# Kernel optimization log

Hardware: AMD Instinct MI355X
Metric: run time of the kernel (lower is better)

The kernel has to match this reference:

```python
import jax, jax.numpy as jnp
from jax import lax
import numpy as np

D_MODEL = 1024
BATCH = 16
SEQ = 256
DEPTH = 4
DEC_BATCH = 2
DEC_SEQ = 2048
PAST_LEN = 256

GRID_W = 64
EPS = 1e-6
NEG_INF = -1e30
NA_HEADS = 8
NA_HEAD_DIM = 64
NA_WIDTH = NA_HEADS * NA_HEAD_DIM
NA_WIN_H = 8
NA_WIN_W = 16
NA_BAND_W = 2 * NA_WIN_W
LRU_WIDTH = 512
LRU_BLOCKS = 8
LRU_BLOCK = LRU_WIDTH // LRU_BLOCKS
LRU_CONV = 4
LRU_C = 8.0
CONV_WIDTH = 512
CONV_K = 3
SPLIT_SIZES = (NA_WIDTH,) * 4 + (LRU_WIDTH,) * 2 + (CONV_WIDTH,) * 4 + (D_MODEL,) * 3
IN_COLS = sum(SPLIT_SIZES)
SPLIT_IDX = tuple(np.cumsum(SPLIT_SIZES)[:-1].tolist())


def _rmsnorm(x, g):
    x32 = x.astype(jnp.float32)
    y = x32 * lax.rsqrt(jnp.mean(x32 * x32, axis=-1, keepdims=True) + EPS)
    return y.astype(x.dtype) * g


def _dwconv(x, w, left, right):
    K = w.shape[0]
    L = x.shape[1]
    xp = jnp.pad(x, ((0, 0), (left, right), (0, 0)))
    y = w[0] * xp[:, 0:L]
    for j in range(1, K):
        y = y + w[j] * xp[:, j:j + L]
    return y


def _lin_combine(e1, e2):
    a1, b1 = e1
    a2, b2 = e2
    return a1 * a2, a2 * b1 + b2


def _rglru(u, wa, ba, wx, bx, lam, h0, reverse):
    bsz, L, W = u.shape
    ub = u.reshape(bsz, L, LRU_BLOCKS, LRU_BLOCK)
    r = jax.nn.sigmoid(jnp.einsum('blnj,njk->blnk', ub, wa).reshape(bsz, L, W) + ba)
    i = jax.nn.sigmoid(jnp.einsum('blnj,njk->blnk', ub, wx).reshape(bsz, L, W) + bx)
    log_a = (-LRU_C * r.astype(jnp.float32)) * jax.nn.softplus(-lam.astype(jnp.float32))
    a = jnp.exp(log_a)
    b = jnp.sqrt(-jnp.expm1(2.0 * log_a)) * (i * u).astype(jnp.float32)
    a_cum, h = lax.associative_scan(_lin_combine, (a, b), axis=1, reverse=reverse)
    if h0 is not None:
        h = h + a_cum * h0.astype(jnp.float32)[:, None, :]
    h_last = h[:, 0] if reverse else h[:, -1]
    return h.astype(u.dtype), h_last.astype(u.dtype)


def _context_attention(q, k, v):
    s = jnp.einsum('bqhd,bkhd->bhqk', q, k).astype(jnp.float32) * (NA_HEAD_DIM ** -0.5)
    p = jax.nn.softmax(s, axis=-1).astype(v.dtype)
    o = jnp.einsum('bhqk,bkhd->bqhd', p, v)
    return o.reshape(q.shape[0], q.shape[1], NA_WIDTH)


def _neighbourhood_attention(q, k, v, ctx_k, ctx_v, rpb):
    bsz, L, H, Dh = q.shape
    rows = L // GRID_W
    kh = min(NA_WIN_H, rows)
    kw, kb = NA_WIN_W, NA_BAND_W
    ncb = GRID_W // kw
    r = np.arange(rows)
    row_idx = np.clip(r - kh // 2, 0, rows - kh)[:, None] + np.arange(kh)[None, :]
    win_start = np.clip(np.arange(GRID_W) - kw // 2, 0, GRID_W - kw)
    q_col = (np.arange(ncb) * kw)[:, None] + np.arange(kw)[None, :]
    band_idx = np.clip(np.arange(ncb) * kw - kw // 2, 0, GRID_W - kb)[:, None] + np.arange(kb)[None, :]
    qs = win_start[q_col][:, :, None]
    col_valid = (band_idx[:, None, :] >= qs) & (band_idx[:, None, :] < qs + kw)
    row_off = row_idx - r[:, None] + NA_WIN_H - 1
    col_off = np.clip(band_idx[:, None, :] - q_col[:, :, None], 1 - kw, kw - 1) + kw - 1
    bias = rpb[:, row_off[:, None, None, :, None], col_off[None, :, :, None, :]].astype(jnp.float32)
    bias = jnp.where(col_valid[None, None, :, :, None, :], bias, NEG_INF)
    bias = jnp.transpose(bias, (1, 2, 0, 3, 4, 5)).reshape(rows, ncb, H, kw, kh * kb)
    ri = row_idx[:, None, :, None]
    ci = band_idx[None, :, None, :]
    k_band = k.reshape(bsz, rows, GRID_W, H, Dh)[:, ri, ci]
    v_band = v.reshape(bsz, rows, GRID_W, H, Dh)[:, ri, ci]
    q_blk = q.reshape(bsz, rows, ncb, kw, H, Dh)
    scale = Dh ** -0.5
    s_loc = jnp.einsum('brnqhd,brnikhd->brnhqik', q_blk, k_band).reshape(bsz, rows, ncb, H, kw, kh * kb)
    s_ctx = jnp.einsum('brnqhd,bchd->brnhqc', q_blk, ctx_k)
    s = jnp.concatenate([s_loc.astype(jnp.float32) * scale + bias,
                         s_ctx.astype(jnp.float32) * scale], axis=-1)
    p = jax.nn.softmax(s, axis=-1).astype(v.dtype)
    p_loc = p[..., :kh * kb].reshape(bsz, rows, ncb, H, kw, kh, kb)
    p_ctx = p[..., kh * kb:]
    o = (jnp.einsum('brnhqik,brnikhd->brnqhd', p_loc, v_band)
         + jnp.einsum('brnhqc,bchd->brnqhd', p_ctx, ctx_v))
    return o.reshape(bsz, L, H * Dh)


def _layer(x, cond, norm_g, w_mod, b_mod, w_in, na_rpb, lru_conv_w, lru_conv_b,
           lru_wa, lru_ba, lru_wx, lru_bx, lru_lam, conv_w, w_br_na, w_br_lru,
           w_br_conv, w_out, ctx_k=None, ctx_v=None, ctx_h=None):
    bsz, L, _ = x.shape
    shift, scale, gate = jnp.split(jax.nn.silu(cond) @ w_mod + b_mod, 3, axis=-1)
    xm = _rmsnorm(x, norm_g) * (1.0 + scale[:, None]) + shift[:, None]
    (q, k, v, g_na, u, g_lru, c_b, c_c, c_h, g_conv,
     m_na, m_lru, m_conv) = jnp.split(xm @ w_in, SPLIT_IDX, axis=-1)
    heads = (bsz, L, NA_HEADS, NA_HEAD_DIM)
    q, k, v = q.reshape(heads), k.reshape(heads), v.reshape(heads)
    is_ctx = ctx_k is None
    if is_ctx:
        o_na = _context_attention(q, k, v)
        h0_f, h0_b = None, None
    else:
        o_na = _neighbourhood_attention(q, k, v, ctx_k, ctx_v, na_rpb)
        h0_f, h0_b = ctx_h[:, 0], ctx_h[:, 1]
    u_f = _dwconv(u, lru_conv_w[0], LRU_CONV - 1, 0) + lru_conv_b[0]
    u_b = _dwconv(u, lru_conv_w[1], 0, LRU_CONV - 1) + lru_conv_b[1]
    h_f, hT_f = _rglru(u_f, lru_wa[0], lru_ba[0], lru_wx[0], lru_bx[0], lru_lam[0], h0_f, False)
    h_b, hT_b = _rglru(u_b, lru_wa[1], lru_ba[1], lru_wx[1], lru_bx[1], lru_lam[1], h0_b, True)
    o_conv = c_b * _dwconv(c_c * c_h, conv_w, CONV_K // 2, CONV_K - 1 - CONV_K // 2)
    merged = (jax.nn.sigmoid(m_na) * ((o_na * jax.nn.silu(g_na)) @ w_br_na)
              + jax.nn.sigmoid(m_lru) * (((h_f + h_b) * jax.nn.silu(g_lru)) @ w_br_lru)
              + jax.nn.sigmoid(m_conv) * ((o_conv * jax.nn.silu(g_conv)) @ w_br_conv))
    x = x + gate[:, None] * (merged @ w_out)
    if is_ctx:
        return x, k, v, jnp.stack([hT_f, hT_b], axis=1)
    return x


def setup_inputs(seed: int = 0) -> dict:
    key = jax.random.key(seed)
    ks = jax.random.split(key, 26)

    def nrm(i, shape, s):
        return jax.random.normal(ks[i], shape, jnp.float32) * s

    d = D_MODEL
    u = jax.random.uniform(ks[25], (DEPTH, 2, LRU_WIDTH), jnp.float32, 0.9, 0.999)
    a0 = u ** (1.0 / LRU_C)
    return {
        'x_prompt': nrm(0, (BATCH, SEQ, d), 1.0),
        'x_sample': nrm(1, (DEC_BATCH, DEC_SEQ, d), 1.0),
        'cache_k': nrm(2, (DEC_BATCH, DEPTH, PAST_LEN, NA_HEADS, NA_HEAD_DIM), 1.0),
        'cache_v': nrm(3, (DEC_BATCH, DEPTH, PAST_LEN, NA_HEADS, NA_HEAD_DIM), 1.0),
        'state_lru': nrm(4, (DEC_BATCH, DEPTH, 2, LRU_WIDTH), 0.5),
        'c': nrm(5, (DEC_BATCH, d), 1.0),
        'c_ctx': nrm(6, (d,), 1.0),
        'norm_g': 1.0 + nrm(7, (DEPTH, d), 0.02),
        'w_mod': nrm(8, (DEPTH, d, 3 * d), 0.5 * d ** -0.5),
        'b_mod': nrm(9, (DEPTH, 3 * d), 0.01),
        'w_in': nrm(10, (DEPTH, d, IN_COLS), d ** -0.5),
        'na_rpb': nrm(11, (DEPTH, NA_HEADS, 2 * NA_WIN_H - 1, 2 * NA_WIN_W - 1), 0.1),
        'lru_conv_w': nrm(12, (DEPTH, 2, LRU_CONV, LRU_WIDTH), LRU_CONV ** -0.5),
        'lru_conv_b': nrm(13, (DEPTH, 2, LRU_WIDTH), 0.01),
        'lru_wa': nrm(14, (DEPTH, 2, LRU_BLOCKS, LRU_BLOCK, LRU_BLOCK), LRU_BLOCK ** -0.5),
        'lru_ba': nrm(15, (DEPTH, 2, LRU_WIDTH), 0.01),
        'lru_wx': nrm(16, (DEPTH, 2, LRU_BLOCKS, LRU_BLOCK, LRU_BLOCK), LRU_BLOCK ** -0.5),
        'lru_bx': nrm(17, (DEPTH, 2, LRU_WIDTH), 0.01),
        'lru_lam': jnp.log(a0) - jnp.log1p(-a0),
        'conv_w': nrm(18, (DEPTH, CONV_K, CONV_WIDTH), CONV_K ** -0.5),
        'w_br_na': nrm(19, (DEPTH, NA_WIDTH, d), NA_WIDTH ** -0.5),
        'w_br_lru': nrm(20, (DEPTH, LRU_WIDTH, d), LRU_WIDTH ** -0.5),
        'w_br_conv': nrm(21, (DEPTH, CONV_WIDTH, d), CONV_WIDTH ** -0.5),
        'w_out': nrm(22, (DEPTH, d, d), d ** -0.5),
        'final_g': 1.0 + nrm(23, (d,), 0.02),
    }


def reference(x_prompt, x_sample, cache_k, cache_v, state_lru, c, c_ctx, norm_g, w_mod, b_mod,
              w_in, na_rpb, lru_conv_w, lru_conv_b, lru_wa, lru_ba, lru_wx, lru_bx, lru_lam,
              conv_w, w_br_na, w_br_lru, w_br_conv, w_out, final_g):
    xp, xs = x_prompt, x_sample
    cond_ctx = c_ctx[None, :]
    new_k, new_v, new_h = [], [], []
    for l in range(DEPTH):
        lw = (norm_g[l], w_mod[l], b_mod[l], w_in[l], na_rpb[l], lru_conv_w[l], lru_conv_b[l],
              lru_wa[l], lru_ba[l], lru_wx[l], lru_bx[l], lru_lam[l], conv_w[l],
              w_br_na[l], w_br_lru[l], w_br_conv[l], w_out[l])
        xp, k_l, v_l, h_l = _layer(xp, cond_ctx, *lw)
        new_k.append(k_l)
        new_v.append(v_l)
        new_h.append(h_l)
        xs = _layer(xs, c, *lw, cache_k[:, l], cache_v[:, l], state_lru[:, l])
    y_prompt = _rmsnorm(xp, final_g)
    y_sample = _rmsnorm(xs, final_g)
    new_cache_k = jnp.stack(new_k, axis=1)
    new_cache_v = jnp.stack(new_v, axis=1)
    new_state_lru = jnp.stack(new_h, axis=1)
    return (y_prompt, y_sample, new_cache_k, new_cache_v, new_state_lru)
```

## Files before the change

kernel.hip:

```cpp
#include <hip/hip_runtime.h>
#include <hip/hip_cooperative_groups.h>
#include <cstdio>
#include <cstring>
namespace cg = cooperative_groups;

typedef unsigned short u16;
using bf16x8 = __attribute__((ext_vector_type(8))) short;
using f32x4 = __attribute__((ext_vector_type(4))) float;
using u32x4 = __attribute__((ext_vector_type(4))) unsigned;

#define NTHREADS 512
#define SMEM_BYTES 131072
#define DYN_LDS (SMEM_BYTES + 64)

struct Params {
  const float *x_prompt, *x_sample, *cache_k, *cache_v, *state_lru, *c, *c_ctx, *norm_g, *w_mod, *b_mod,
      *w_in, *na_rpb, *lru_conv_w, *lru_conv_b, *lru_wa, *lru_ba, *lru_wx, *lru_bx, *lru_lam, *conv_w,
      *w_br_na, *w_br_lru, *w_br_conv, *w_out, *final_g;
  float* out;
  u16 *wt_in, *wt_br, *wt_out, *wgT, *ckb, *cvT, *xm, *P, *Vt, *Ana, *Alru, *Aconv, *merged, *hloc, *acum;
  float *mod, *xbuf, *Atot, *Htot, *sp8;
  unsigned* bar;
  int phase_lo, phase_hi;
};

__device__ __forceinline__ int otid() { int t = threadIdx.x & 255; asm volatile("" : "+v"(t)); return t; }
__device__ __forceinline__ int otid512() { int t = threadIdx.x; asm volatile("" : "+v"(t)); return t; }
__device__ __forceinline__ int vbid() { return blockIdx.x * 2 + __builtin_amdgcn_readfirstlane((int)(threadIdx.x >> 8)); }
#define NVB ((int)gridDim.x * 2)
__device__ __forceinline__ unsigned f2bf(float f) {
  unsigned u = __float_as_uint(f);
  u += 0x7fffu + ((u >> 16) & 1u);
  return u >> 16;
}
__device__ __forceinline__ float bf2f(unsigned h) { return __uint_as_float(h << 16); }
__device__ __forceinline__ unsigned pack2(float a, float b) { return f2bf(a) | (f2bf(b) << 16); }
__device__ __forceinline__ float sigm(float x) { return __builtin_amdgcn_rcpf(1.f + __expf(-x)); }
__device__ __forceinline__ float silu(float x) { return x * __builtin_amdgcn_rcpf(1.f + __expf(-x)); }
__device__ __forceinline__ float lo16(unsigned w) { return __uint_as_float(w << 16); }
__device__ __forceinline__ float hi16(unsigned w) { return __uint_as_float(w & 0xffff0000u); }

__device__ void transpose_unit(const float* __restrict__ src, int N, u16* __restrict__ dst, int K, int k0, int n0,
                               float* sm) {
  const int tid = otid();
#pragma unroll
  for (int i = 0; i < 4; ++i) {
    int r = (tid >> 4) + i * 16, c4 = (tid & 15) * 4;
    float4 v = *(const float4*)(src + (size_t)(k0 + r) * N + n0 + c4);
    sm[r * 65 + c4 + 0] = v.x; sm[r * 65 + c4 + 1] = v.y; sm[r * 65 + c4 + 2] = v.z; sm[r * 65 + c4 + 3] = v.w;
  }
  __syncthreads();
  const int n = tid >> 2, kq = (tid & 3) * 16;
  unsigned w[8];
#pragma unroll
  for (int kk = 0; kk < 8; ++kk) w[kk] = pack2(sm[(kq + 2 * kk) * 65 + n], sm[(kq + 2 * kk + 1) * 65 + n]);
  uint4* d = (uint4*)(dst + (size_t)(n0 + n) * K + k0 + kq);
  d[0] = make_uint4(w[0], w[1], w[2], w[3]);
  d[1] = make_uint4(w[4], w[5], w[6], w[7]);
  __syncthreads();
}

__device__ void phase0(const Params& p, char* smem) {
  float* sm = (float*)smem;
  const int tid = otid();
  const int NU = 384 + 8192 + 1536 + 1024 + 512 + 512 + 128 + 2048;
  for (int u = vbid(); u < NU; u += NVB) {
    int v = u;
    if (v < 384) {
      int l = v / 96, cgp = v % 96;
      int c = cgp * 32 + (tid & 31), kg = tid >> 5;
      float a0 = 0.f, a1 = 0.f, a2 = 0.f;
      const float* w = p.w_mod + (size_t)l * 1024 * 3072 + c;
      for (int k = kg * 128; k < kg * 128 + 128; ++k) {
        float wv = w[(size_t)k * 3072];
        a0 += silu(p.c_ctx[k]) * wv; a1 += silu(p.c[k]) * wv; a2 += silu(p.c[1024 + k]) * wv;
      }
      sm[(kg * 3 + 0) * 32 + (tid & 31)] = a0;
      sm[(kg * 3 + 1) * 32 + (tid & 31)] = a1;
      sm[(kg * 3 + 2) * 32 + (tid & 31)] = a2;
      __syncthreads();
      if (tid < 96) {
        int cond = tid >> 5, cc = tid & 31;
        float s = p.b_mod[l * 3072 + cgp * 32 + cc];
#pragma unroll
        for (int g = 0; g < 8; ++g) s += sm[(g * 3 + cond) * 32 + cc];
        p.mod[(size_t)(l * 3 + cond) * 3072 + cgp * 32 + cc] = s;
      }
      __syncthreads();
      continue;
    }
    v -= 384;
    if (v < 8192) {
      int l = v >> 11, r = v & 2047, kt = r >> 7, nt = r & 127;
      transpose_unit(p.w_in + (size_t)l * 1024 * 8192, 8192, p.wt_in + (size_t)l * 8192 * 1024, 1024, kt * 64, nt * 64, sm);
      continue;
    }
    v -= 8192;
    if (v < 1536) {
      int l = v / 384, r = v % 384, br = r >> 7, q = r & 127, kt = q >> 4, nt = q & 15;
      u16* dst = p.wt_br + (size_t)(l * 3 + br) * 1024 * 512;
      if (br == 0) transpose_unit(p.w_br_na + (size_t)l * 512 * 1024, 1024, dst, 512, kt * 64, nt * 64, sm);
      else if (br == 1) transpose_unit(p.w_br_lru + (size_t)l * 512 * 1024, 1024, dst, 512, kt * 64, nt * 64, sm);
      else transpose_unit(p.w_br_conv + (size_t)l * 512 * 1024, 1024, dst, 512, kt * 64, nt * 64, sm);
      continue;
    }
    v -= 1536;
    if (v < 1024) {
      int l = v >> 8, r = v & 255, kt = r >> 4, nt = r & 15;
      transpose_unit(p.w_out + (size_t)l * 1024 * 1024, 1024, p.wt_out + (size_t)l * 1024 * 1024, 1024, kt * 64, nt * 64, sm);
      continue;
    }
    v -= 1024;
    if (v < 512) {
      size_t idx = ((size_t)v * 256 + tid) * 8;
      float4 a = *(const float4*)(p.cache_k + idx), b = *(const float4*)(p.cache_k + idx + 4);
      *(uint4*)(p.ckb + idx) = make_uint4(pack2(a.x, a.y), pack2(a.z, a.w), pack2(b.x, b.y), pack2(b.z, b.w));
      continue;
    }
    v -= 512;
    if (v < 512) {
      int g = v * 256 + tid;
      int d = g & 63, h = (g >> 6) & 7, kg = (g >> 9) & 31, bl = g >> 14;
      float f[8];
#pragma unroll
      for (int j = 0; j < 8; ++j) f[j] = p.cache_v[((size_t)(bl * 256 + kg * 8 + j) * 8 + h) * 64 + d];
      *(uint4*)(p.cvT + ((size_t)(bl * 8 + h) * 64 + d) * 256 + kg * 8) =
          make_uint4(pack2(f[0], f[1]), pack2(f[2], f[3]), pack2(f[4], f[5]), pack2(f[6], f[7]));
      continue;
    }
    v -= 512;
    if (v >= 128) {
      v -= 128;
      const size_t o = ((size_t)(v & 1023) * 256 + tid) * 16;
      if (v < 1024) {
#pragma unroll
        for (int i = 0; i < 4; ++i) *(float4*)(p.xbuf + o + i * 4) = *(const float4*)(p.x_prompt + o + i * 4);
      } else {
#pragma unroll
        for (int i = 0; i < 4; ++i) *(float4*)(p.xbuf + 4194304 + o + i * 4) = *(const float4*)(p.x_sample + o + i * 4);
      }
      continue;
    }
    {
      int blk = v & 7, gate = (v >> 3) & 1, dir = (v >> 4) & 1, l = v >> 5;
      if (v == 0) {
        for (int i = tid; i < 4096; i += 256) p.sp8[i] = 8.f * log1pf(expf(-p.lru_lam[i]));
      }
      const size_t so = (size_t)((l * 2 + dir) * 8 + blk) * 4096;
      u16* dst = p.wgT + (size_t)v * 4096;
      for (int idx = tid; idx < 4096; idx += 256) {
        int k = idx >> 6, j = idx & 63;
        float wv;
        if (gate) wv = p.lru_wx[so + j * 64 + k]; else wv = p.lru_wa[so + j * 64 + k];
        dst[idx] = (u16)f2bf(wv);
      }
    }
  }
}

__device__ __forceinline__ const float* xrow(const Params& p, int l, int t) {
  return p.xbuf + (size_t)t * 1024;
}
__device__ __forceinline__ float wave_sum(float v) {
#pragma unroll
  for (int o = 32; o >= 1; o >>= 1) v += __shfl_xor(v, o);
  return v;
}

__device__ void phaseN(const Params& p, int l) {
  const int lane = otid() & 63, wave = otid() >> 6;
  const float* g = p.norm_g + l * 1024;
  for (int t = vbid() * 4 + wave; t < 8192; t += NVB * 4) {
    const float* x = xrow(p, l, t);
    float4 v[4];
    float ss = 0.f;
#pragma unroll
    for (int i = 0; i < 4; ++i) {
      v[i] = *(const float4*)(x + i * 256 + lane * 4);
      ss += v[i].x * v[i].x + v[i].y * v[i].y + v[i].z * v[i].z + v[i].w * v[i].w;
    }
    ss = wave_sum(ss);
    float rstd = rsqrtf(ss * (1.f / 1024.f) + 1e-6f);
    int cid = t < 4096 ? 0 : 1 + ((t - 4096) >> 11);
    const float* md = p.mod + (size_t)(l * 3 + cid) * 3072;
#pragma unroll
    for (int i = 0; i < 4; ++i) {
      int c = i * 256 + lane * 4;
      float4 gg = *(const float4*)(g + c), sh = *(const float4*)(md + c), sc = *(const float4*)(md + 1024 + c);
      float y0 = v[i].x * rstd * gg.x * (1.f + sc.x) + sh.x;
      float y1 = v[i].y * rstd * gg.y * (1.f + sc.y) + sh.y;
      float y2 = v[i].z * rstd * gg.z * (1.f + sc.z) + sh.z;
      float y3 = v[i].w * rstd * gg.w * (1.f + sc.w) + sh.w;
      *(uint2*)(p.xm + (size_t)t * 1024 + c) = make_uint2(pack2(y0, y1), pack2(y2, y3));
    }
  }
}

__device__ void phaseF(const Params& p) {
  const int lane = otid() & 63, wave = otid() >> 6;
  for (int t = vbid() * 4 + wave; t < 8192; t += NVB * 4) {
    const float* x = p.xbuf + (size_t)t * 1024;
    float4 v[4];
    float ss = 0.f;
#pragma unroll
    for (int i = 0; i < 4; ++i) {
      v[i] = *(const float4*)(x + i * 256 + lane * 4);
      ss += v[i].x * v[i].x + v[i].y * v[i].y + v[i].z * v[i].z + v[i].w * v[i].w;
    }
    ss = wave_sum(ss);
    float rstd = rsqrtf(ss * (1.f / 1024.f) + 1e-6f);
#pragma unroll
    for (int i = 0; i < 4; ++i) {
      int c = i * 256 + lane * 4;
      float4 gg = *(const float4*)(p.final_g + c);
      *(float4*)(p.out + (size_t)t * 1024 + c) =
          make_float4(v[i].x * rstd * gg.x, v[i].y * rstd * gg.y, v[i].z * rstd * gg.z, v[i].w * rstd * gg.w);
    }
  }
}

__device__ __forceinline__ int perm64(int r) { return (r & 0x43) | ((r & 0x30) >> 2) | ((r & 0x0c) << 2); }

template <int MI, int NJ, int WM, int WN, bool SWAP, bool PERM_A, bool PERM_B>
__device__ __forceinline__ void gemm_mainloop(const u16* __restrict__ A, int lda, const u16* __restrict__ B, int ldb,
                                              int K, f32x4 (&acc)[MI][NJ], char* smem) {
  constexpr int AR = WM * MI * 16, BR = WN * NJ * 16;
  constexpr int A_BYTES = AR * 128, STAGE = (AR + BR) * 128;
  const int tid = otid512(), lane = tid & 63, wave = tid >> 6;
  const int wm = wave / WN, wn = wave % WN, fr = lane & 15, fq = lane >> 4;
  const int lr = tid >> 3, lc = (tid & 7) ^ ((lr >> 1) & 7);
  const u16* ag = A + (size_t)(PERM_A ? perm64(lr) : lr) * lda + lc * 8;
  const u16* bg = B + (size_t)(PERM_B ? perm64(lr) : lr) * ldb + lc * 8;
  char* sA = smem + tid * 16;
  char* sB = smem + A_BYTES + tid * 16;
#define GLDS(gp, lp) __builtin_amdgcn_global_load_lds((const unsigned*)(gp), (unsigned*)(lp), 16, 0, 0)
#pragma unroll
  for (int i = 0; i < AR / 64; ++i) GLDS(ag + (size_t)i * 64 * lda, sA + i * 8192);
#pragma unroll
  for (int i = 0; i < BR / 64; ++i) GLDS(bg + (size_t)i * 64 * ldb, sB + i * 8192);
  asm volatile("s_waitcnt vmcnt(0)" ::: "memory");
  __syncthreads();
  const int swz_r = (fr >> 1) & 7;
  const int aoff = (wm * MI * 16 + fr) * 128, boff = A_BYTES + (wn * NJ * 16 + fr) * 128;
  const int nk = K >> 6;
  for (int kt = 0; kt < nk; ++kt) {
    const int cur = kt & 1;
    if (kt + 1 < nk) {
#pragma unroll
      for (int i = 0; i < AR / 64; ++i) GLDS(ag + (size_t)i * 64 * lda + (kt + 1) * 64, sA + (cur ^ 1) * STAGE + i * 8192);
#pragma unroll
      for (int i = 0; i < BR / 64; ++i) GLDS(bg + (size_t)i * 64 * ldb + (kt + 1) * 64, sB + (cur ^ 1) * STAGE + i * 8192);
    }
    const char* cA = smem + cur * STAGE + aoff;
    const char* cB = smem + cur * STAGE + boff;
#pragma unroll
    for (int ks = 0; ks < 2; ++ks) {
      bf16x8 af[MI], bfr[NJ];
      const int ch = ((ks * 4 + fq) ^ swz_r) << 4;
#pragma unroll
      for (int j = 0; j < NJ; ++j) bfr[j] = *(const bf16x8*)(cB + j * 2048 + ch);
#pragma unroll
      for (int i = 0; i < MI; ++i) af[i] = *(const bf16x8*)(cA + i * 2048 + ch);
#pragma unroll
      for (int i = 0; i < MI; ++i)
#pragma unroll
        for (int j = 0; j < NJ; ++j) {
          if (SWAP) acc[i][j] = __builtin_amdgcn_mfma_f32_16x16x32_bf16(bfr[j], af[i], acc[i][j], 0, 0, 0);
          else acc[i][j] = __builtin_amdgcn_mfma_f32_16x16x32_bf16(af[i], bfr[j], acc[i][j], 0, 0, 0);
        }
    }
    asm volatile("s_waitcnt vmcnt(0)" ::: "memory");
    __syncthreads();
  }
#undef GLDS
}

template <int MI, int NJ>
__device__ __forceinline__ void zero_acc(f32x4 (&acc)[MI][NJ]) {
#pragma unroll
  for (int i = 0; i < MI; ++i)
#pragma unroll
    for (int j = 0; j < NJ; ++j) acc[i][j] = f32x4{0.f, 0.f, 0.f, 0.f};
}

__device__ void phaseA(const Params& p, int l, char* smem) {
  const int tid = otid512(), lane = tid & 63, wave = tid >> 6;
  const int wm = wave >> 2, wn = wave & 3, fr = lane & 15, fq = lane >> 4;
  const u16* W = p.wt_in + (size_t)l * 8192 * 1024;
  float* newk = p.out + 8388608;
  float* newv = p.out + 16777216;
  for (int id = blockIdx.x; id < 1024; id += gridDim.x) {
    const int xcd = id & 7, j_ = id >> 3;
    const int mt = xcd * 4 + (j_ & 3), nt = (j_ >> 5) * 8 + ((j_ >> 2) & 7);
    const int m0 = mt * 256, n0 = nt * 256;
    f32x4 acc[8][4];
    zero_acc<8, 4>(acc);
    const u16* A = p.xm + (size_t)m0 * 1024;
    const u16* B = W + (size_t)n0 * 1024;
    if (n0 >= 1024 && n0 < 1536) {
      gemm_mainloop<8, 4, 2, 4, false, true, false>(A, 1024, B, 1024, 1024, acc, smem);
#pragma unroll
      for (int g = 0; g < 2; ++g)
#pragma unroll
        for (int j = 0; j < 4; ++j) {
          const int tok0 = m0 + wm * 128 + g * 64 + fq * 16;
          const int vc = n0 + wn * 64 + j * 16 + fr - 1024;
          uint4 w0 = make_uint4(pack2(acc[g * 4 + 0][j][0], acc[g * 4 + 0][j][1]), pack2(acc[g * 4 + 0][j][2], acc[g * 4 + 0][j][3]),
                                pack2(acc[g * 4 + 1][j][0], acc[g * 4 + 1][j][1]), pack2(acc[g * 4 + 1][j][2], acc[g * 4 + 1][j][3]));
          uint4 w1 = make_uint4(pack2(acc[g * 4 + 2][j][0], acc[g * 4 + 2][j][1]), pack2(acc[g * 4 + 2][j][2], acc[g * 4 + 2][j][3]),
                                pack2(acc[g * 4 + 3][j][0], acc[g * 4 + 3][j][1]), pack2(acc[g * 4 + 3][j][2], acc[g * 4 + 3][j][3]));
          *(uint4*)(p.Vt + (size_t)vc * 8192 + tok0) = w0;
          *(uint4*)(p.Vt + (size_t)vc * 8192 + tok0 + 8) = w1;
          if (tok0 < 4096) {
#pragma unroll
            for (int i4 = 0; i4 < 4; ++i4)
#pragma unroll
              for (int jj = 0; jj < 4; ++jj) {
                const int t = tok0 + i4 * 4 + jj;
                newv[((size_t)((t >> 8) * 4 + l) * 256 + (t & 255)) * 512 + vc] = acc[g * 4 + i4][j][jj];
              }
          }
        }
    } else {
      gemm_mainloop<8, 4, 2, 4, true, false, true>(A, 1024, B, 1024, 1024, acc, smem);
      const bool isK = (n0 >= 512 && n0 < 1024);
#pragma unroll
      for (int i = 0; i < 8; ++i) {
        const int t = m0 + wm * 128 + i * 16 + fr;
        const int col = n0 + wn * 64 + fq * 16;
        uint4 w0 = make_uint4(pack2(acc[i][0][0], acc[i][0][1]), pack2(acc[i][0][2], acc[i][0][3]),
                              pack2(acc[i][1][0], acc[i][1][1]), pack2(acc[i][1][2], acc[i][1][3]));
        uint4 w1 = make_uint4(pack2(acc[i][2][0], acc[i][2][1]), pack2(acc[i][2][2], acc[i][2][3]),
                              pack2(acc[i][3][0], acc[i][3][1]), pack2(acc[i][3][2], acc[i][3][3]));
        *(uint4*)(p.P + (size_t)t * 8192 + col) = w0;
        *(uint4*)(p.P + (size_t)t * 8192 + col + 8) = w1;
        if (isK && t < 4096) {
          float* dst = newk + ((size_t)((t >> 8) * 4 + l) * 256 + (t & 255)) * 512 + (col - 512);
#pragma unroll
          for (int j = 0; j < 4; ++j) *(float4*)(dst + j * 4) = make_float4(acc[i][j][0], acc[i][j][1], acc[i][j][2], acc[i][j][3]);
        }
      }
    }
  }
}

__device__ __forceinline__ bf16x8 ld16(const u16* ptr) { return *(const bf16x8*)ptr; }

__device__ void attn_unit(const Params& p, int l, int unit, char* smem) {
  const int lane = otid() & 63, fr = lane & 15, fq = lane >> 4;
  const bool lat = unit >= 2048;
  int b, h, qtok0, r = 0, n = 0, row0 = 0, band0 = 0;
  if (!lat) {
    b = unit >> 7; h = (unit >> 4) & 7;
    qtok0 = b * 256 + (unit & 15) * 16;
  } else {
    int u = unit - 2048;
    b = u >> 10; r = (u >> 5) & 31; n = (u >> 3) & 3; h = u & 7;
    qtok0 = 4096 + b * 2048 + r * 64 + n * 16;
    row0 = min(max(r - 4, 0), 24);
    band0 = min(max(16 * n - 8, 0), 32);
  }
  const u16* qp = p.P + (size_t)(qtok0 + fr) * 8192 + h * 64 + fq * 8;
  const bf16x8 q0 = ld16(qp), q1 = ld16(qp + 32);
  f32x4 o[4];
#pragma unroll
  for (int dt = 0; dt < 4; ++dt) o[dt] = f32x4{0.f, 0.f, 0.f, 0.f};
  float m = -1e30f, lsum = 0.f;
  float* rpb = (float*)(smem + 57344 + __builtin_amdgcn_readfirstlane(otid() >> 6) * 2048);
  if (lat) {
    const float* rg = p.na_rpb + (size_t)(l * 8 + h) * 15 * 31;
#pragma unroll
    for (int i = 0; i < 8; ++i) {
      const int idx = lane + 64 * i;
      if (idx < 465) rpb[idx] = rg[idx];
    }
    asm volatile("s_waitcnt vmcnt(0) lgkmcnt(0)" ::: "memory");
  }
  const int qc = 16 * n + fr;
  const int wst = min(max(qc - 8, 0), 48);
  const int nchunks = lat ? 8 : 4;
  const u16 *kb, *vb;
  int kstride, kslab, vstride, vslab;
#define CHUNK_PTRS(c)                                                                                          \
  if (!lat) {                                                                                                  \
    const size_t key0 = (size_t)b * 256 + (c) * 64;                                                            \
    kb = p.P + key0 * 8192 + 512 + h * 64; kstride = 8192; kslab = 32 * 8192;                                  \
    vb = p.Vt + (size_t)(h * 64) * 8192 + key0; vstride = 8192; vslab = 32;                                    \
  } else if ((c) < 4) {                                                                                        \
    const size_t tok = 4096 + (size_t)b * 2048 + (row0 + (c) * 2) * 64 + band0;                                \
    kb = p.P + tok * 8192 + 512 + h * 64; kstride = 8192; kslab = 64 * 8192;                                   \
    vb = p.Vt + (size_t)(h * 64) * 8192 + tok; vstride = 8192; vslab = 64;                                     \
  } else {                                                                                                     \
    kb = p.ckb + ((size_t)(b * 4 + l) * 256 + ((c) - 4) * 64) * 512 + h * 64; kstride = 512; kslab = 32 * 512; \
    vb = p.cvT + (size_t)((b * 4 + l) * 8 + h) * 64 * 256 + ((c) - 4) * 64; vstride = 256; vslab = 32;         \
  }
  bf16x8 kf[8];
  CHUNK_PTRS(0);
#pragma unroll
  for (int mt = 0; mt < 4; ++mt) {
    const u16* kp = kb + (size_t)(mt >> 1) * kslab + (size_t)((fr >> 2) * 8 + (mt & 1) * 4 + (fr & 3)) * kstride + fq * 8;
    kf[2 * mt] = ld16(kp); kf[2 * mt + 1] = ld16(kp + 32);
  }
#pragma unroll 1
  for (int c = 0; c < nchunks; ++c) {
    const bool local = lat && c < 4;
    bf16x8 vf[8];
#pragma unroll
    for (int sl = 0; sl < 2; ++sl)
#pragma unroll
      for (int dt = 0; dt < 4; ++dt) vf[sl * 4 + dt] = ld16(vb + sl * vslab + (size_t)(dt * 16 + fr) * vstride + fq * 8);
    float bs[16];
    if (local) {
#pragma unroll
      for (int mt = 0; mt < 4; ++mt) {
        const int row_off = row0 + c * 2 + (mt >> 1) - r + 7;
#pragma unroll
        for (int jj = 0; jj < 4; ++jj) {
          const int kc = band0 + fq * 8 + (mt & 1) * 4 + jj;
          const int col_off = min(max(kc - qc, -15), 15) + 15;
          bs[mt * 4 + jj] = rpb[row_off * 31 + col_off];
        }
      }
    } else {
#pragma unroll
      for (int e = 0; e < 16; ++e) bs[e] = 0.f;
    }
    __builtin_amdgcn_sched_barrier(0);
    f32x4 s[4];
#pragma unroll
    for (int mt = 0; mt < 4; ++mt) {
      f32x4 z = f32x4{0.f, 0.f, 0.f, 0.f};
      z = __builtin_amdgcn_mfma_f32_16x16x32_bf16(kf[2 * mt], q0, z, 0, 0, 0);
      s[mt] = __builtin_amdgcn_mfma_f32_16x16x32_bf16(kf[2 * mt + 1], q1, z, 0, 0, 0);
    }
    __builtin_amdgcn_sched_barrier(0);
    if (c + 1 < nchunks) {
      CHUNK_PTRS(c + 1);
#pragma unroll
      for (int mt = 0; mt < 4; ++mt) {
        const u16* kp = kb + (size_t)(mt >> 1) * kslab + (size_t)((fr >> 2) * 8 + (mt & 1) * 4 + (fr & 3)) * kstride + fq * 8;
        kf[2 * mt] = ld16(kp); kf[2 * mt + 1] = ld16(kp + 32);
      }
    }
    __builtin_amdgcn_sched_barrier(0);
    float cmax = -1e30f;
#pragma unroll
    for (int mt = 0; mt < 4; ++mt)
#pragma unroll
      for (int jj = 0; jj < 4; ++jj) {
        float v = s[mt][jj] * 0.125f + bs[mt * 4 + jj];
        const int kc = band0 + fq * 8 + (mt & 1) * 4 + jj;
        const bool valid = !local || ((kc >= wst) && (kc < wst + 16));
        v = valid ? v : -1e30f;
        s[mt][jj] = v;
        cmax = fmaxf(cmax, v);
      }
    cmax = fmaxf(cmax, __shfl_xor(cmax, 16));
    cmax = fmaxf(cmax, __shfl_xor(cmax, 32));
    const float mnew = fmaxf(m, cmax);
    const float alpha = __expf(m - mnew);
    m = mnew;
    lsum *= alpha;
#pragma unroll
    for (int dt = 0; dt < 4; ++dt) o[dt] *= alpha;
#pragma unroll
    for (int mt = 0; mt < 4; ++mt)
#pragma unroll
      for (int jj = 0; jj < 4; ++jj) {
        float pv = __expf(s[mt][jj] - m);
        lsum += pv;
        s[mt][jj] = pv;
      }
#pragma unroll
    for (int sl = 0; sl < 2; ++sl) {
      u32x4 pw = {pack2(s[2 * sl][0], s[2 * sl][1]), pack2(s[2 * sl][2], s[2 * sl][3]),
                  pack2(s[2 * sl + 1][0], s[2 * sl + 1][1]), pack2(s[2 * sl + 1][2], s[2 * sl + 1][3])};
      bf16x8 pb = __builtin_bit_cast(bf16x8, pw);
// ... 147 lines not shown

__device__ void phaseB(const Params& p, int l, char* smem, int mode = 0) {
  const int wave = __builtin_amdgcn_readfirstlane(otid() >> 6);
  for (int it = vbid(); it < 3072; it += NVB) {
    if (it < 1024) { if (mode != 2) attn_unit(p, l, it * 4 + wave, smem); }
    else if (mode != 1) lru_unit(p, l, it - 1024, smem);
  }
}

__device__ __forceinline__ void unpack8(uint4 v, float (&f)[8]) {
  f[0] = lo16(v.x); f[1] = hi16(v.x); f[2] = lo16(v.y); f[3] = hi16(v.y);
  f[4] = lo16(v.z); f[5] = hi16(v.z); f[6] = lo16(v.w); f[7] = hi16(v.w);
}
__device__ void phaseB2(const Params& p, int l, char* smem) {
  const int tid = otid();
  float* scar = (float*)smem;
  float* new_state = p.out + 25165824;
  for (int u = vbid(); u < 512; u += NVB) {
    const int cs = u >> 2, quarter = u & 3;
    int first, c, nch, b, seq_lo, seq_hi;
    const bool lat = cs >= 64;
    if (!lat) { b = cs >> 2; c = cs & 3; nch = 4; first = b * 4; seq_lo = b * 256; seq_hi = seq_lo + 256; }
    else { b = (cs - 64) >> 5; c = (cs - 64) & 31; nch = 32; first = 64 + b * 32; seq_lo = 4096 + b * 2048; seq_hi = seq_lo + 2048; }
    {
      const int dir = tid >> 7, ch = quarter * 128 + (tid & 127);
      float carry = lat ? p.state_lru[(size_t)((b * 4 + l) * 2 + dir) * 512 + ch] : 0.f;
      const int nprev = dir ? (nch - 1 - c) : c;
      const int start = dir ? (nch - 1) : 0, step = dir ? -1 : 1;
      if (!lat) {
        float A_[3], H_[3];
#pragma unroll
        for (int s = 0; s < 3; ++s) {
          const int cc = min(max(start + step * s, 0), 3);
          const size_t ix = (size_t)((first + cc) * 2 + dir) * 512 + ch;
          A_[s] = p.Atot[ix]; H_[s] = p.Htot[ix];
        }
#pragma unroll
        for (int s = 0; s < 3; ++s) if (s < nprev) carry = A_[s] * carry + H_[s];
        const bool last = dir ? (c == 0) : (c == 3);
        if (last) {
          const size_t ix = (size_t)(cs * 2 + dir) * 512 + ch;
          new_state[(size_t)((b * 4 + l) * 2 + dir) * 512 + ch] = p.Atot[ix] * carry + p.Htot[ix];
        }
      } else {
        float A_[31], H_[31];
#pragma unroll
        for (int s = 0; s < 31; ++s) {
          const int cc = min(max(start + step * s, 0), 31);
          const size_t ix = (size_t)((first + cc) * 2 + dir) * 512 + ch;
          A_[s] = p.Atot[ix]; H_[s] = p.Htot[ix];
        }
#pragma unroll
        for (int s = 0; s < 31; ++s) if (s < nprev) carry = A_[s] * carry + H_[s];
      }
      scar[tid] = carry;
    }
    __syncthreads();
    {
      const int c8 = tid & 15, ch0 = quarter * 128 + c8 * 8;
      float cf[8], cb[8], w0[8], w1[8], w2[8];
#pragma unroll
      for (int e = 0; e < 8; ++e) {
        cf[e] = scar[c8 * 8 + e]; cb[e] = scar[128 + c8 * 8 + e];
        w0[e] = p.conv_w[(l * 3 + 0) * 512 + ch0 + e]; w1[e] = p.conv_w[(l * 3 + 1) * 512 + ch0 + e];
        w2[e] = p.conv_w[(l * 3 + 2) * 512 + ch0 + e];
      }
#pragma unroll 2
      for (int i = 0; i < 4; ++i) {
        const int t = cs * 64 + (tid >> 4) + i * 16;
        const u16* pr = p.P + (size_t)t * 8192 + ch0;
        const uint4 z4 = make_uint4(0u, 0u, 0u, 0u);
        uint4 hf4 = *(const uint4*)(p.hloc + (size_t)t * 512 + ch0), af4 = *(const uint4*)(p.acum + (size_t)t * 512 + ch0);
        uint4 hb4 = *(const uint4*)(p.hloc + ((size_t)8192 + t) * 512 + ch0), ab4 = *(const uint4*)(p.acum + ((size_t)8192 + t) * 512 + ch0);
        uint4 gl4 = *(const uint4*)(pr + 2560), cb4 = *(const uint4*)(pr + 3072), gc4 = *(const uint4*)(pr + 4608);
        uint4 cc1 = *(const uint4*)(pr + 3584), chh1 = *(const uint4*)(pr + 4096);
        uint4 cc0 = z4, chh0 = z4, cc2 = z4, chh2 = z4;
        if (t - 1 >= seq_lo) { cc0 = *(const uint4*)(pr - 8192 + 3584); chh0 = *(const uint4*)(pr - 8192 + 4096); }
        if (t + 1 < seq_hi) { cc2 = *(const uint4*)(pr + 8192 + 3584); chh2 = *(const uint4*)(pr + 8192 + 4096); }
        float hf[8], af[8], hb[8], ab[8], gl[8], cbv[8], gc[8], a0[8], b0[8], a1[8], b1[8], a2[8], b2[8], ol[8], oc[8];
        unpack8(hf4, hf); unpack8(af4, af); unpack8(hb4, hb); unpack8(ab4, ab); unpack8(gl4, gl); unpack8(cb4, cbv); unpack8(gc4, gc);
        unpack8(cc0, a0); unpack8(chh0, b0); unpack8(cc1, a1); unpack8(chh1, b1); unpack8(cc2, a2); unpack8(chh2, b2);
#pragma unroll
        for (int e = 0; e < 8; ++e) {
          float h = (hf[e] + af[e] * cf[e]) + (hb[e] + ab[e] * cb[e]);
          ol[e] = h * silu(gl[e]);
          float conv = w0[e] * (a0[e] * b0[e]) + w1[e] * (a1[e] * b1[e]) + w2[e] * (a2[e] * b2[e]);
          oc[e] = cbv[e] * conv * silu(gc[e]);
        }
        *(uint4*)(p.Alru + (size_t)t * 512 + ch0) = make_uint4(pack2(ol[0], ol[1]), pack2(ol[2], ol[3]), pack2(ol[4], ol[5]), pack2(ol[6], ol[7]));
        *(uint4*)(p.Aconv + (size_t)t * 512 + ch0) = make_uint4(pack2(oc[0], oc[1]), pack2(oc[2], oc[3]), pack2(oc[4], oc[5]), pack2(oc[6], oc[7]));
      }
    }
    __syncthreads();
  }
}

__device__ void phaseC1(const Params& p, int l, char* smem) {
  const int tid = otid512(), lane = tid & 63, wave = tid >> 6;
  const int wm = wave >> 1, wn = wave & 1, fr = lane & 15, fq = lane >> 4;
  for (int id = blockIdx.x; id < 256; id += gridDim.x) {
    const int xcd = id & 7, j_ = id >> 3;
    const int mt = xcd * 4 + (j_ >> 3), nt = j_ & 7;
    const int m0 = mt * 256, n0 = nt * 128;
    f32x4 tot[4][4];
    zero_acc<4, 4>(tot);
#pragma unroll 1
    for (int br = 0; br < 3; ++br) {
      f32x4 acc[4][4];
      zero_acc<4, 4>(acc);
      const u16* A = p.Ana + (size_t)br * 8192 * 512 + (size_t)m0 * 512;
      const u16* B = p.wt_br + (size_t)(l * 3 + br) * 1024 * 512 + (size_t)n0 * 512;
      gemm_mainloop<4, 4, 4, 2, true, false, true>(A, 512, B, 512, 512, acc, smem);
#pragma unroll
      for (int i = 0; i < 4; ++i) {
        const int t = m0 + wm * 64 + i * 16 + fr;
        const int col = n0 + wn * 64 + fq * 16;
        const u16* gp = p.P + (size_t)t * 8192 + 5120 + br * 1024 + col;
        uint4 g0 = *(const uint4*)gp, g1 = *(const uint4*)(gp + 8);
        tot[i][0][0] += sigm(lo16(g0.x)) * acc[i][0][0]; tot[i][0][1] += sigm(hi16(g0.x)) * acc[i][0][1];
        tot[i][0][2] += sigm(lo16(g0.y)) * acc[i][0][2]; tot[i][0][3] += sigm(hi16(g0.y)) * acc[i][0][3];
        tot[i][1][0] += sigm(lo16(g0.z)) * acc[i][1][0]; tot[i][1][1] += sigm(hi16(g0.z)) * acc[i][1][1];
        tot[i][1][2] += sigm(lo16(g0.w)) * acc[i][1][2]; tot[i][1][3] += sigm(hi16(g0.w)) * acc[i][1][3];
        tot[i][2][0] += sigm(lo16(g1.x)) * acc[i][2][0]; tot[i][2][1] += sigm(hi16(g1.x)) * acc[i][2][1];
        tot[i][2][2] += sigm(lo16(g1.y)) * acc[i][2][2]; tot[i][2][3] += sigm(hi16(g1.y)) * acc[i][2][3];
        tot[i][3][0] += sigm(lo16(g1.z)) * acc[i][3][0]; tot[i][3][1] += sigm(hi16(g1.z)) * acc[i][3][1];
        tot[i][3][2] += sigm(lo16(g1.w)) * acc[i][3][2]; tot[i][3][3] += sigm(hi16(g1.w)) * acc[i][3][3];
      }
    }
#pragma unroll
    for (int i = 0; i < 4; ++i) {
      const int t = m0 + wm * 64 + i * 16 + fr;
      const int col = n0 + wn * 64 + fq * 16;
      uint4 w0 = make_uint4(pack2(tot[i][0][0], tot[i][0][1]), pack2(tot[i][0][2], tot[i][0][3]),
                            pack2(tot[i][1][0], tot[i][1][1]), pack2(tot[i][1][2], tot[i][1][3]));
      uint4 w1 = make_uint4(pack2(tot[i][2][0], tot[i][2][1]), pack2(tot[i][2][2], tot[i][2][3]),
                            pack2(tot[i][3][0], tot[i][3][1]), pack2(tot[i][3][2], tot[i][3][3]));
      *(uint4*)(p.merged + (size_t)t * 1024 + col) = w0;
      *(uint4*)(p.merged + (size_t)t * 1024 + col + 8) = w1;
    }
  }
}

__device__ void phaseC2(const Params& p, int l, char* smem) {
  const int tid = otid512(), lane = tid & 63, wave = tid >> 6;
  const int wm = wave >> 1, wn = wave & 1, fr = lane & 15, fq = lane >> 4;
  for (int id = blockIdx.x; id < 256; id += gridDim.x) {
    const int xcd = id & 7, j_ = id >> 3;
    const int mt = xcd * 4 + (j_ >> 3), nt = j_ & 7;
    const int m0 = mt * 256, n0 = nt * 128;
    f32x4 acc[4][4];
    zero_acc<4, 4>(acc);
    gemm_mainloop<4, 4, 4, 2, true, false, true>(p.merged + (size_t)m0 * 1024, 1024,
                                                 p.wt_out + (size_t)l * 1024 * 1024 + (size_t)n0 * 1024, 1024, 1024, acc, smem);
#pragma unroll
    for (int i = 0; i < 4; ++i) {
      const int t = m0 + wm * 64 + i * 16 + fr;
      const int col = n0 + wn * 64 + fq * 16;
      const int cid = t < 4096 ? 0 : 1 + ((t - 4096) >> 11);
      const float* gt = p.mod + (size_t)(l * 3 + cid) * 3072 + 2048 + col;
      float* xr = p.xbuf + (size_t)t * 1024 + col;
#pragma unroll
      for (int j = 0; j < 4; ++j) {
        float4 g4 = *(const float4*)(gt + j * 4);
        float4 xo = *(const float4*)(xr + j * 4);
        *(float4*)(xr + j * 4) = make_float4(xo.x + g4.x * acc[i][j][0], xo.y + g4.y * acc[i][j][1],
                                             xo.z + g4.z * acc[i][j][2], xo.w + g4.w * acc[i][j][3]);
      }
    }
  }
}

#define XB_TMO      128
#define XB_XCNT(j)  (256  + 64 * (j))
#define XB_XSUB(j)  (1280 + 64 * (j))
#define XB_XGEN(j)  (2304 + 64 * (j))
#define XB_TOP      3328
#define XB_TOPGEN   3392
#define XCD_BAR_WORDS 3456
#define XB_SPIN_CAP (1u << 18)
#define LAS __attribute__((address_space(3)))
__device__ __forceinline__ unsigned xb_ld(unsigned* p) { return __hip_atomic_load(p, __ATOMIC_RELAXED, __HIP_MEMORY_SCOPE_AGENT); }
__device__ __forceinline__ unsigned xb_add(unsigned* p, unsigned v) { return __hip_atomic_fetch_add(p, v, __ATOMIC_RELAXED, __HIP_MEMORY_SCOPE_AGENT); }
__device__ __forceinline__ unsigned xb_xcc_id() { return (unsigned)__builtin_amdgcn_s_getreg((3 << 11) | 20) & 0xFu; }
#define XB_SPIN(cond, bar) do { unsigned _sp = 0; while (cond) { __builtin_amdgcn_s_sleep(1); \
    if ((++_sp & 255u) == 0u) { if (xb_ld(&(bar)[XB_TMO])) break; if (_sp > XB_SPIN_CAP) { atomicAdd(&(bar)[XB_TMO], 1u); break; } } } } while (0)
struct XcdBarrier { unsigned* bar; unsigned x; volatile LAS unsigned* st; };
__device__ __forceinline__ XcdBarrier xcd_barrier_post(unsigned* bar, volatile LAS unsigned* st) {
  XcdBarrier b; b.bar = bar; b.x = xb_xcc_id(); b.st = st;
  if (threadIdx.x == 0) (void)xb_add(&bar[XB_XCNT(b.x)], 1u);
  return b;
}
__device__ __forceinline__ void xcd_barrier_complete(unsigned* bar, unsigned x, unsigned& nloc, unsigned& nx) {
  const unsigned G = gridDim.x * gridDim.y * gridDim.z;
  unsigned sum, cnt, mine, sp = 0u;
  for (;;) {
    sum = 0u; cnt = 0u; mine = 0u;
#pragma unroll
    for (unsigned j = 0; j < 16; ++j) { const unsigned c = xb_ld(&bar[XB_XCNT(j)]); sum += c; cnt += (c > 0u) ? 1u : 0u; mine = (j == x) ? c : mine; }
    if (sum == G) break;
    __builtin_amdgcn_s_sleep(1);
    if ((++sp & 255u) == 0u) { if (xb_ld(&bar[XB_TMO])) break; if (sp > XB_SPIN_CAP) { atomicAdd(&bar[XB_TMO], 1u); break; } }
  }
  nloc = mine > 0u ? mine : 1u; nx = cnt > 0u ? cnt : 1u;
}
__device__ __forceinline__ void xcd_barrier(const XcdBarrier& b) {
  asm volatile("s_waitcnt vmcnt(0)" ::: "memory");
  __syncthreads();
  if (threadIdx.x == 0) {
    unsigned* bar = b.bar;
    __builtin_amdgcn_s_waitcnt(0);
    unsigned nloc = b.st[0], nx = b.st[1];
    if (nloc == 0u) { xcd_barrier_complete(bar, b.x, nloc, nx); b.st[0] = nloc; b.st[1] = nx; }
    const unsigned old = xb_add(&bar[XB_XSUB(b.x)], 1u);
    const unsigned gen = old / nloc;
    if (old + 1u == (gen + 1u) * nloc) {
      __builtin_amdgcn_fence(__ATOMIC_RELEASE, "agent");
      asm volatile("s_waitcnt vmcnt(0)" ::: "memory");
      const unsigned og = xb_add(&bar[XB_TOP], 1u);
      const unsigned tg = og / nx;
      if (og + 1u == (tg + 1u) * nx) xb_add(&bar[XB_TOPGEN], 1u);
      else XB_SPIN(xb_ld(&bar[XB_TOPGEN]) == tg, bar);
      __builtin_amdgcn_fence(__ATOMIC_ACQUIRE, "agent");
      xb_add(&bar[XB_XGEN(b.x)], 1u);
      asm volatile("s_waitcnt vmcnt(0)" ::: "memory");
    } else {
      XB_SPIN(xb_ld(&bar[XB_XGEN(b.x)]) == gen, bar);
      __builtin_amdgcn_fence(__ATOMIC_ACQUIRE, "agent");
      asm volatile("s_waitcnt vmcnt(0)" ::: "memory");
    }
  }
  __syncthreads();
}

#ifndef PROBE
#define PROBE 0
#endif
__global__ void __launch_bounds__(NTHREADS) mega(Params p) {
  extern __shared__ __attribute__((aligned(16))) char dsm[];
  char* smem = dsm;
  char* hsm = dsm + __builtin_amdgcn_readfirstlane((int)(threadIdx.x >> 8)) * 65536;
  cg::grid_group grid = cg::this_grid();
  if (threadIdx.x == 0) *(uint4*)(dsm + SMEM_BYTES) = make_uint4(0u, 0u, 0u, 0u);
  __syncthreads();
  XcdBarrier xb = xcd_barrier_post(p.bar, (volatile LAS unsigned*)(dsm + SMEM_BYTES));
  const int lo = p.phase_lo, hi = p.phase_hi;
  if (hi > 1000) grid.sync();
#define GRID_SYNC() xcd_barrier(xb)
#define RUN_PHASE(PH, CALL) { const int ph_ = (PH); if (ph_ >= lo && ph_ < hi) { CALL; if (ph_ + 1 < hi) GRID_SYNC(); } }
#define RUN_PHASE_REP(PID, PH, CALL) { RUN_PHASE(PH, CALL); if (PROBE == (PID)) { RUN_PHASE(PH, CALL); } }
  RUN_PHASE_REP(1, 0, phase0(p, hsm));
#pragma unroll 1
  for (int l = 0; l < 4; ++l) {
    RUN_PHASE_REP(2, 1 + l * 6, phaseN(p, l));
    RUN_PHASE_REP(3, 2 + l * 6, phaseA(p, l, smem));
    RUN_PHASE_REP(4, 3 + l * 6, phaseB(p, l, hsm));
    if (PROBE == 8) { phaseB(p, l, hsm, 1); GRID_SYNC(); }
    if (PROBE == 9) { phaseB(p, l, hsm, 2); GRID_SYNC(); }
    RUN_PHASE_REP(5, 4 + l * 6, phaseB2(p, l, hsm));
    RUN_PHASE_REP(6, 5 + l * 6, phaseC1(p, l, smem));
    RUN_PHASE(6 + l * 6, phaseC2(p, l, smem));
    if (PROBE == 7) { for (int e = 0; e < 6; ++e) GRID_SYNC(); }
  }
  RUN_PHASE(25, phaseF(p));
}

extern "C" void kernel_launch(void* const* d_in, const int* in_sizes, int n_in, void* d_out, int out_size, void* d_ws,
                              size_t ws_size, hipStream_t stream) {
  static int grid_blocks = 0;
  if (!grid_blocks) {
    int dev = 0, cus = 0, per_cu = 0;
    hipGetDevice(&dev);
    hipDeviceGetAttribute(&cus, hipDeviceAttributeMultiprocessorCount, dev);
    hipFuncSetAttribute((const void*)mega, hipFuncAttributeMaxDynamicSharedMemorySize, DYN_LDS);
    hipOccupancyMaxActiveBlocksPerMultiprocessor(&per_cu, mega, NTHREADS, DYN_LDS);
    if (per_cu > 1) per_cu = 1;
    if (per_cu < 1) per_cu = 1;
    grid_blocks = cus * per_cu;
  }
  Params p;
  memset(&p, 0, sizeof(p));
  const float** fp = (const float**)&p;
  for (int i = 0; i < 25; ++i) fp[i] = (const float*)d_in[i];
  p.out = (float*)d_out;
  char* w = (char*)d_ws;
  size_t off = 0;
  auto take = [&](size_t bytes) { char* r = w + off; off += (bytes + 255) & ~(size_t)255; return r; };
  p.wt_in = (u16*)take((size_t)4 * 8192 * 1024 * 2);
  p.wt_br = (u16*)take((size_t)4 * 3 * 1024 * 512 * 2);
  p.wt_out = (u16*)take((size_t)4 * 1024 * 1024 * 2);
  p.wgT = (u16*)take((size_t)128 * 4096 * 2);
  p.ckb = (u16*)take((size_t)2 * 4 * 256 * 512 * 2);
  p.cvT = (u16*)take((size_t)2 * 4 * 256 * 512 * 2);
  p.xm = (u16*)take((size_t)8192 * 1024 * 2);
  p.P = (u16*)take((size_t)8192 * 8192 * 2);
  p.Vt = (u16*)take((size_t)512 * 8192 * 2);
  p.Ana = (u16*)take((size_t)8192 * 512 * 2);
  p.Alru = (u16*)take((size_t)8192 * 512 * 2);
  p.Aconv = (u16*)take((size_t)8192 * 512 * 2);
  p.merged = (u16*)take((size_t)8192 * 1024 * 2);
  p.hloc = (u16*)take((size_t)2 * 8192 * 512 * 2);
  p.acum = (u16*)take((size_t)2 * 8192 * 512 * 2);
  p.mod = (float*)take((size_t)4 * 3 * 3072 * 4);
  p.xbuf = (float*)take((size_t)8192 * 1024 * 4);
  p.Atot = (float*)take((size_t)128 * 2 * 512 * 4);
  p.Htot = (float*)take((size_t)128 * 2 * 512 * 4);
  p.sp8 = (float*)take((size_t)4096 * 4);
  p.bar = (unsigned*)take((size_t)XCD_BAR_WORDS * 4);
  if (off > ws_size) { fprintf(stderr, "workspace too small: need %zu have %zu\n", off, ws_size); return; }
#ifdef MULTI_LAUNCH
  for (int ph = 0; ph < 26; ++ph) {
    p.phase_lo = ph; p.phase_hi = ph + 1;
    hipLaunchKernelGGL(mega, dim3(grid_blocks), dim3(NTHREADS), DYN_LDS, stream, p);
  }
#else
  p.phase_lo = 0; p.phase_hi = 26;
  hipMemsetAsync(p.bar, 0, (size_t)XCD_BAR_WORDS * 4, stream);
  void* args[] = {&p};
  hipError_t e = hipLaunchCooperativeKernel((void*)mega, dim3(grid_blocks), dim3(NTHREADS), args, DYN_LDS, stream);
  if (e != hipSuccess) fprintf(stderr, "cooperative launch failed: %s (grid %d)\n", hipGetErrorString(e), grid_blocks);
#endif
}
```

Measured before the change: 1.714 ms.

## Deepen GEMM pipeline to four K=32 stages and interleave MFMA with LDS reads

The shared GEMM mainloop is rebuilt with K-tiles of 32 instead of 64, a four-stage LDS ring with three tiles in flight, and counted vmcnt waits, so a single barrier per step replaces the wait-all-then-sync pattern. This targets global-load latency stalls in the non-phaseA GEMMs such as the output projection. PhaseA keeps the old 64-wide loop, now renamed, which gains explicit sched_group_barrier interleaving of LDS reads with MFMAs and a lighter s_barrier. A probe hook that repeats the output GEMM is also added and is off by default. The trade-off is more barriers per K and possible LDS-capacity or register pressure.

```diff
diff --git a/kernel.hip b/kernel.hip
--- a/kernel.hip
+++ b/kernel.hip
@@ -9,6 +9,9 @@
 using f32x4 = __attribute__((ext_vector_type(4))) float;
 using u32x4 = __attribute__((ext_vector_type(4))) unsigned;
 
+#ifndef PROBE
+#define PROBE 0
+#endif
 #define NTHREADS 512
 #define SMEM_BYTES 131072
 #define DYN_LDS (SMEM_BYTES + 64)
@@ -222,7 +225,7 @@
 __device__ __forceinline__ int perm64(int r) { return (r & 0x43) | ((r & 0x30) >> 2) | ((r & 0x0c) << 2); }
 
 template <int MI, int NJ, int WM, int WN, bool SWAP, bool PERM_A, bool PERM_B>
-__device__ __forceinline__ void gemm_mainloop(const u16* __restrict__ A, int lda, const u16* __restrict__ B, int ldb,
+__device__ __forceinline__ void gemm_mainloop64(const u16* __restrict__ A, int lda, const u16* __restrict__ B, int ldb,
                                               int K, f32x4 (&acc)[MI][NJ], char* smem) {
   constexpr int AR = WM * MI * 16, BR = WN * NJ * 16;
   constexpr int A_BYTES = AR * 128, STAGE = (AR + BR) * 128;
@@ -251,27 +254,102 @@
 #pragma unroll
       for (int i = 0; i < BR / 64; ++i) GLDS(bg + (size_t)i * 64 * ldb + (kt + 1) * 64, sB + (cur ^ 1) * STAGE + i * 8192);
     }
+    __builtin_amdgcn_sched_barrier(0);
     const char* cA = smem + cur * STAGE + aoff;
     const char* cB = smem + cur * STAGE + boff;
+    bf16x8 af[2][MI], bfr[2][NJ];
 #pragma unroll
     for (int ks = 0; ks < 2; ++ks) {
-      bf16x8 af[MI], bfr[NJ];
       const int ch = ((ks * 4 + fq) ^ swz_r) << 4;
 #pragma unroll
-      for (int j = 0; j < NJ; ++j) bfr[j] = *(const bf16x8*)(cB + j * 2048 + ch);
-#pragma unroll
-      for (int i = 0; i < MI; ++i) af[i] = *(const bf16x8*)(cA + i * 2048 + ch);
+      for (int j = 0; j < NJ; ++j) bfr[ks][j] = *(const bf16x8*)(cB + j * 2048 + ch);
+#pragma unroll
+      for (int i = 0; i < MI; ++i) af[ks][i] = *(const bf16x8*)(cA + i * 2048 + ch);
+    }
+#pragma unroll
+    for (int ks = 0; ks < 2; ++ks)
 #pragma unroll
       for (int i = 0; i < MI; ++i)
 #pragma unroll
         for (int j = 0; j < NJ; ++j) {
-          if (SWAP) acc[i][j] = __builtin_amdgcn_mfma_f32_16x16x32_bf16(bfr[j], af[i], acc[i][j], 0, 0, 0);
-          else acc[i][j] = __builtin_amdgcn_mfma_f32_16x16x32_bf16(af[i], bfr[j], acc[i][j], 0, 0, 0);
+          if (SWAP) acc[i][j] = __builtin_amdgcn_mfma_f32_16x16x32_bf16(bfr[ks][j], af[ks][i], acc[i][j], 0, 0, 0);
+          else acc[i][j] = __builtin_amdgcn_mfma_f32_16x16x32_bf16(af[ks][i], bfr[ks][j], acc[i][j], 0, 0, 0);
         }
-    }
+    __builtin_amdgcn_sched_group_barrier(0x100, 8, 0);
+#pragma unroll
+    for (int g = 0; g < 2 * (MI + NJ) - 8; ++g) {
+      __builtin_amdgcn_sched_group_barrier(0x008, 2, 0);
+      __builtin_amdgcn_sched_group_barrier(0x100, 1, 0);
+    }
+    __builtin_amdgcn_sched_group_barrier(0x008, 2 * MI * NJ - 2 * (2 * (MI + NJ) - 8), 0);
+    __builtin_amdgcn_sched_barrier(0);
     asm volatile("s_waitcnt vmcnt(0)" ::: "memory");
-    __syncthreads();
-  }
+    __builtin_amdgcn_s_barrier();
+    asm volatile("" ::: "memory");
+  }
+#undef GLDS
+}
+
+template <int N> __device__ __forceinline__ void wait_vmcnt() {
+  if (N == 0) asm volatile("s_waitcnt vmcnt(0)" ::: "memory");
+  else if (N == 3) asm volatile("s_waitcnt vmcnt(3)" ::: "memory");
+  else if (N == 4) asm volatile("s_waitcnt vmcnt(4)" ::: "memory");
+  else if (N == 6) asm volatile("s_waitcnt vmcnt(6)" ::: "memory");
+  else if (N == 8) asm volatile("s_waitcnt vmcnt(8)" ::: "memory");
+  else asm volatile("s_waitcnt vmcnt(0)" ::: "memory");
+}
+
+template <int MI, int NJ, int WM, int WN, bool SWAP, bool PERM_A, bool PERM_B>
+__device__ __forceinline__ void gemm_mainloop(const u16* __restrict__ A, int lda, const u16* __restrict__ B, int ldb,
+                                              int K, f32x4 (&acc)[MI][NJ], char* smem) {
+  constexpr int AR = WM * MI * 16, BR = WN * NJ * 16;
+  constexpr int A_BYTES = AR * 64, STAGE = (AR + BR) * 64;
+  constexpr int LA = AR / 128, LB = BR / 128, NL = LA + LB;
+  const int tid = otid512(), lane = tid & 63, wave = tid >> 6;
+  const int wm = wave / WN, wn = wave % WN, fr = lane & 15, fq = lane >> 4;
+  const int lr = tid >> 2, lc = (tid & 3) ^ ((4 - ((lr >> 2) & 3)) & 3);
+  const u16* ag = A + (size_t)(PERM_A ? perm64(lr) : lr) * lda + lc * 8;
+  const u16* bg = B + (size_t)(PERM_B ? perm64(lr) : lr) * ldb + lc * 8;
+  char* sA = smem + tid * 16;
+  char* sB = smem + A_BYTES + tid * 16;
+#define GLDS(gp, lp) __builtin_amdgcn_global_load_lds((const unsigned*)(gp), (unsigned*)(lp), 16, 0, 0)
+#define ISSUE_TILE(kt_, st_)                                                                         \
+  {                                                                                                  \
+    _Pragma("unroll") for (int i = 0; i < LA; ++i)                                                   \
+        GLDS(ag + (size_t)i * 128 * lda + (kt_) * 32, sA + (st_) * STAGE + i * 8192);                \
+    _Pragma("unroll") for (int i = 0; i < LB; ++i)                                                   \
+        GLDS(bg + (size_t)i * 128 * ldb + (kt_) * 32, sB + (st_) * STAGE + i * 8192);                \
+  }
+  const int nk = K >> 5;
+  ISSUE_TILE(0, 0);
+  ISSUE_TILE(1, 1);
+  ISSUE_TILE(2, 2);
+  const int rch = (fq ^ ((4 - ((fr >> 2) & 3)) & 3)) << 4;
+  const int aoff = (wm * MI * 16 + fr) * 64 + rch, boff = A_BYTES + (wn * NJ * 16 + fr) * 64 + rch;
+  for (int kt = 0; kt < nk; ++kt) {
+    if (kt + 2 < nk) wait_vmcnt<2 * NL>();
+    else if (kt + 1 < nk) wait_vmcnt<NL>();
+    else wait_vmcnt<0>();
+    __builtin_amdgcn_s_barrier();
+    asm volatile("" ::: "memory");
+    if (kt + 3 < nk) ISSUE_TILE(kt + 3, (kt + 3) & 3);
+    const char* cA = smem + (kt & 3) * STAGE + aoff;
+    const char* cB = smem + (kt & 3) * STAGE + boff;
+    bf16x8 af[MI], bfr[NJ];
+#pragma unroll
+    for (int j = 0; j < NJ; ++j) bfr[j] = *(const bf16x8*)(cB + j * 1024);
+#pragma unroll
+    for (int i = 0; i < MI; ++i) af[i] = *(const bf16x8*)(cA + i * 1024);
+#pragma unroll
+    for (int i = 0; i < MI; ++i)
+#pragma unroll
+      for (int j = 0; j < NJ; ++j) {
+        if (SWAP) acc[i][j] = __builtin_amdgcn_mfma_f32_16x16x32_bf16(bfr[j], af[i], acc[i][j], 0, 0, 0);
+        else acc[i][j] = __builtin_amdgcn_mfma_f32_16x16x32_bf16(af[i], bfr[j], acc[i][j], 0, 0, 0);
+      }
+  }
+  __syncthreads();
+#undef ISSUE_TILE
 #undef GLDS
 }
 
@@ -298,7 +376,7 @@
     const u16* A = p.xm + (size_t)m0 * 1024;
     const u16* B = W + (size_t)n0 * 1024;
     if (n0 >= 1024 && n0 < 1536) {
-      gemm_mainloop<8, 4, 2, 4, false, true, false>(A, 1024, B, 1024, 1024, acc, smem);
+      gemm_mainloop64<8, 4, 2, 4, false, true, false>(A, 1024, B, 1024, 1024, acc, smem);
 #pragma unroll
       for (int g = 0; g < 2; ++g)
 #pragma unroll
@@ -322,7 +400,7 @@
           }
         }
     } else {
-      gemm_mainloop<8, 4, 2, 4, true, false, true>(A, 1024, B, 1024, 1024, acc, smem);
+      gemm_mainloop64<8, 4, 2, 4, true, false, true>(A, 1024, B, 1024, 1024, acc, smem);
       const bool isK = (n0 >= 512 && n0 < 1024);
 #pragma unroll
       for (int i = 0; i < 8; ++i) {
@@ -776,6 +854,14 @@
     zero_acc<4, 4>(acc);
     gemm_mainloop<4, 4, 4, 2, true, false, true>(p.merged + (size_t)m0 * 1024, 1024,
                                                  p.wt_out + (size_t)l * 1024 * 1024 + (size_t)n0 * 1024, 1024, 1024, acc, smem);
+    if (PROBE == 10) {
+      gemm_mainloop<4, 4, 4, 2, true, false, true>(p.merged + (size_t)m0 * 1024, 1024,
+                                                   p.wt_out + (size_t)l * 1024 * 1024 + (size_t)n0 * 1024, 1024, 1024, acc, smem);
+#pragma unroll
+      for (int i = 0; i < 4; ++i)
+#pragma unroll
+        for (int j = 0; j < 4; ++j) acc[i][j] *= 0.5f;
+    }
 #pragma unroll
     for (int i = 0; i < 4; ++i) {
       const int t = m0 + wm * 64 + i * 16 + fr;
@@ -856,9 +942,6 @@
   __syncthreads();
 }
 
-#ifndef PROBE
-#define PROBE 0
-#endif
 __global__ void __launch_bounds__(NTHREADS) mega(Params p) {
   extern __shared__ __attribute__((aligned(16))) char dsm[];
   char* smem = dsm;
```

After: 1.665 ms. 1.03x faster.
